# Kernel optimization log

Measured on AMD Instinct MI355X. Metric: run time of the kernel, lower is better.

## Reference

```python
"""Hybrid decoder layer: parallel forgetting-attention (FoX) and sliding-window GQA with attention sinks + ALiBi,
merged by per-channel sigmoid gates (Griffin-style), Mamba-style SiLU gate per branch, adaLN conditioning,
DeepNorm post-normalisation.

Inputs:  x (BATCH, SEQ, D_MODEL) float32, c (BATCH, D_MODEL) float32, per-layer parameters with leading DEPTH axis.
Output:  (BATCH, SEQ, D_MODEL).
"""
import jax, jax.numpy as jnp
from jax import lax
import numpy as np

D_MODEL = 2048
BATCH = 1
SEQ = 8192
DEPTH = 1

FOX_HEADS = 8
FOX_HEAD_DIM = 128
FOX_WIDTH = FOX_HEADS * FOX_HEAD_DIM
SWA_Q_HEADS = 16
SWA_KV_HEADS = 4
SWA_HEAD_DIM = 64
SWA_GROUP = SWA_Q_HEADS // SWA_KV_HEADS
SWA_WIDTH = SWA_Q_HEADS * SWA_HEAD_DIM
SWA_KV_WIDTH = SWA_KV_HEADS * SWA_HEAD_DIM
WINDOW = 128
Q_BLOCK = 128
LN_EPS = 1e-5
NEG_INF = -1e30
DEEPNORM_ALPHA = (2.0 * DEPTH) ** 0.25
DEEPNORM_BETA = (8.0 * DEPTH) ** -0.25

_SPLIT_SIZES = (FOX_WIDTH, FOX_WIDTH, FOX_WIDTH, FOX_HEADS,
                SWA_WIDTH, SWA_KV_WIDTH, SWA_KV_WIDTH,
                FOX_WIDTH, SWA_WIDTH,
                D_MODEL, D_MODEL)
IN_WIDTH = sum(_SPLIT_SIZES)
SPLIT_IDX = tuple(int(v) for v in np.cumsum(_SPLIT_SIZES)[:-1])


def _layer_norm(x):
    xf = x.astype(jnp.float32)
    mu = jnp.mean(xf, axis=-1, keepdims=True)
    var = jnp.mean(jnp.square(xf - mu), axis=-1, keepdims=True)
    return ((xf - mu) * lax.rsqrt(var + LN_EPS)).astype(x.dtype)


def _forgetting_attention(q, k, v, fgate_logit, b_f):
    B, S, H, Dh = q.shape
    log_f = jax.nn.log_sigmoid(fgate_logit.astype(jnp.float32) + b_f.astype(jnp.float32))
    cum = jnp.cumsum(log_f, axis=1)
    cum_k = cum.transpose(0, 2, 1)[:, :, None, :]
    nb = S // Q_BLOCK
    qb = q.reshape(B, nb, Q_BLOCK, H, Dh).transpose(1, 0, 2, 3, 4)
    cqb = cum.reshape(B, nb, Q_BLOCK, H).transpose(1, 0, 2, 3)
    qpos = jnp.arange(S, dtype=jnp.int32).reshape(nb, Q_BLOCK)
    kpos = jnp.arange(S, dtype=jnp.int32)
    scale = Dh ** -0.5

    def block(args):
        qi, ci, pi = args
        s = jnp.einsum('bqhd,bkhd->bhqk', qi, k).astype(jnp.float32) * scale
        s = s + ci.transpose(0, 2, 1)[..., None] - cum_k
        mask = kpos[None, :] <= pi[:, None]
        s = jnp.where(mask[None, None], s, NEG_INF)
        p = jax.nn.softmax(s, axis=-1).astype(v.dtype)
        return jnp.einsum('bhqk,bkhd->bqhd', p, v)

    out = lax.map(block, (qb, cqb, qpos))
    return out.transpose(1, 0, 2, 3, 4).reshape(B, S, H * Dh)


def _sliding_window_attention(q, k, v, sinks):
    B, S, HQ, d = q.shape
    nb = S // WINDOW
    qb = q.reshape(B, nb, WINDOW, SWA_KV_HEADS, SWA_GROUP, d)
    kb = k.reshape(B, nb, WINDOW, SWA_KV_HEADS, d)
    vb = v.reshape(B, nb, WINDOW, SWA_KV_HEADS, d)
    pad = ((0, 0), (1, 0), (0, 0), (0, 0), (0, 0))
    kk = jnp.concatenate([jnp.pad(kb, pad)[:, :-1], kb], axis=2)
    vv = jnp.concatenate([jnp.pad(vb, pad)[:, :-1], vb], axis=2)
    s = jnp.einsum('bnqhgd,bnkhd->bnhgqk', qb, kk).astype(jnp.float32) * (d ** -0.5)
    i = jnp.arange(WINDOW, dtype=jnp.int32)[:, None]
    j = jnp.arange(2 * WINDOW, dtype=jnp.int32)[None, :]
    dist = (i - j + WINDOW)
    n = jnp.arange(nb, dtype=jnp.int32)[:, None, None]
    kpos_abs = n * WINDOW - WINDOW + j[None]
    valid = (dist[None] >= 0) & (dist[None] < WINDOW) & (kpos_abs >= 0)
    slopes = 2.0 ** (-8.0 * (jnp.arange(HQ, dtype=jnp.float32) + 1.0) / HQ)
    slopes = slopes.reshape(SWA_KV_HEADS, SWA_GROUP)
    s = s - slopes[:, :, None, None] * dist.astype(jnp.float32)
    s = jnp.where(valid[None, :, None, None], s, NEG_INF)
    sink = jnp.broadcast_to(sinks.astype(jnp.float32).reshape(SWA_KV_HEADS, SWA_GROUP)[:, :, None, None],
                            s.shape[:-1] + (1,))
    p = jax.nn.softmax(jnp.concatenate([s, sink], axis=-1), axis=-1)[..., :-1].astype(v.dtype)
    out = jnp.einsum('bnhgqk,bnkhd->bnqhgd', p, vv)
    return out.reshape(B, S, HQ * d)


def setup_inputs(seed: int = 0) -> dict:
    key = jax.random.key(seed)
    ks = jax.random.split(key, 13)
    f32 = jnp.float32
    nrm = lambda k, shape, s: jax.random.normal(k, shape, f32) * s
    x = nrm(ks[0], (BATCH, SEQ, D_MODEL), 1.0)
    c = nrm(ks[1], (BATCH, D_MODEL), 1.0)
    w_ada = nrm(ks[2], (DEPTH, D_MODEL, 3 * D_MODEL), 0.5 * D_MODEL ** -0.5)
    b_ada = nrm(ks[3], (DEPTH, 3 * D_MODEL), 0.02)
    w_in = nrm(ks[4], (DEPTH, D_MODEL, IN_WIDTH), D_MODEL ** -0.5)
    b_f = jnp.linspace(2.0, 7.0, FOX_HEADS, dtype=f32)[None, :] + nrm(ks[5], (DEPTH, FOX_HEADS), 0.1)
    attn_sinks = nrm(ks[6], (DEPTH, SWA_Q_HEADS), 1.0)
    w_br_fox = nrm(ks[7], (DEPTH, FOX_WIDTH, D_MODEL), DEEPNORM_BETA * FOX_WIDTH ** -0.5)
    w_br_swa = nrm(ks[8], (DEPTH, SWA_WIDTH, D_MODEL), DEEPNORM_BETA * SWA_WIDTH ** -0.5)
    w_out = nrm(ks[9], (DEPTH, D_MODEL, D_MODEL), DEEPNORM_BETA * D_MODEL ** -0.5)
    ln_g = 1.0 + nrm(ks[10], (DEPTH, D_MODEL), 0.02)
    ln_b = nrm(ks[11], (DEPTH, D_MODEL), 0.02)
    return {"x": x, "c": c, "w_ada": w_ada, "b_ada": b_ada, "w_in": w_in, "b_f": b_f,
            "attn_sinks": attn_sinks, "w_br_fox": w_br_fox, "w_br_swa": w_br_swa,
            "w_out": w_out, "ln_g": ln_g, "ln_b": ln_b}


def reference(x, c, w_ada, b_ada, w_in, b_f, attn_sinks, w_br_fox, w_br_swa, w_out, ln_g, ln_b):
    B, S, D = x.shape
    for l in range(DEPTH):
        ada = c @ w_ada[l] + b_ada[l]
        shift, scale, gate = jnp.split(ada, 3, axis=-1)
        h = _layer_norm(x) * (1.0 + scale[:, None, :]) + shift[:, None, :]
        proj = h @ w_in[l]
        (fq, fk, fv, flog, sq, sk, sv, g_fox, g_swa, m_fox, m_swa) = jnp.split(proj, SPLIT_IDX, axis=-1)
        o_fox = _forgetting_attention(fq.reshape(B, S, FOX_HEADS, FOX_HEAD_DIM),
                                      fk.reshape(B, S, FOX_HEADS, FOX_HEAD_DIM),
                                      fv.reshape(B, S, FOX_HEADS, FOX_HEAD_DIM),
                                      flog, b_f[l])
        o_swa = _sliding_window_attention(sq.reshape(B, S, SWA_Q_HEADS, SWA_HEAD_DIM),
                                          sk.reshape(B, S, SWA_KV_HEADS, SWA_HEAD_DIM),
                                          sv.reshape(B, S, SWA_KV_HEADS, SWA_HEAD_DIM),
                                          attn_sinks[l])
        y_fox = (o_fox * jax.nn.silu(g_fox)) @ w_br_fox[l]
        y_swa = (o_swa * jax.nn.silu(g_swa)) @ w_br_swa[l]
        merged = jax.nn.sigmoid(m_fox) * y_fox + jax.nn.sigmoid(m_swa) * y_swa
        sub = merged @ w_out[l]
        z = DEEPNORM_ALPHA * x + gate[:, None, :] * sub
        x = _layer_norm(z) * ln_g[l] + ln_b[l]
    return x
```

## Files before the change

### kernel.hip

```cpp
#include <hip/hip_runtime.h>
#include <hip/hip_cooperative_groups.h>
#include <cstdio>
#include <cstdint>
#include <cmath>
namespace cg = cooperative_groups;
namespace pg8 {
#define PG8_LAS __attribute__((address_space(3)))
typedef unsigned short bf16_t;
typedef short bf16x8 __attribute__((ext_vector_type(8)));
typedef float f32x4 __attribute__((ext_vector_type(4)));
typedef unsigned u32x4 __attribute__((ext_vector_type(4)));
constexpr int BM = 256, BK = 64, HALF = 128, HTB = HALF * BK * 2  , STAGE_BYTES = 8 * HTB, NXCD = 8, WGM = 8;

__host__ __device__ __forceinline__ int lds_byte(int r, int c) { const int st = (r >> 4) * 2 + (c >> 5), rr = r & 15, cc = c & 31, ob = rr * 64 + cc * 2; return st * 1024 + (ob ^ (((ob >> 9) & 1) << 5)); }
__host__ __device__ __forceinline__ void stage_rc(int b, int& R, int& C) { const int st = b / 1024, sb = b % 1024, swz = sb ^ (((sb >> 9) & 1) << 5); R = (st >> 1) * 16 + swz / 64; C = (st & 1) * 32 + (swz % 64) / 2; }
__host__ __device__ __forceinline__ int perm32(int rho) { const int n = rho >> 4, i = rho & 15; return 8 * (i >> 2) + 4 * n + (i & 3); }

struct Unit { int pm, pn; };
struct Gemm { const bf16_t* A; const bf16_t* Bt; int M, N, K; };

struct StaticOrder {
    int nM, nN, nwg, G, c;
    __host__ __device__ void init(int M, int N, int G_, int c_) { nM = M / BM; nN = N / BM; nwg = nM * nN; G = G_; c = c_; }
    __host__ __device__ bool next(int i, Unit& u) const {
// ... 89 lines not shown
#pragma unroll
        for (int bj = 0; bj < 2; ++bj) { const int c = col0 + bj * HALF;
            const f32x4 g0 = *(const f32x4*)(gate + c), g1 = *(const f32x4*)(gate + c + 4);
#pragma unroll
            for (int ai = 0; ai < 2; ++ai)
#pragma unroll
                for (int m = 0; m < 4; ++m) { const size_t r = (size_t)(row0 + ai * HALF + m * 16);
                    const float* xp = x + r * 2048 + c; const f32x4 x0 = *(const f32x4*)xp, x1 = *(const f32x4*)(xp + 4);
                    const f32x4 v0 = x0 * alpha + g0 * acc[ai][bj][m][0], v1 = x1 * alpha + g1 * acc[ai][bj][m][1];
                    float* zp = z + r * 2048 + c; *(f32x4*)zp = v0; *(f32x4*)(zp + 4) = v1;
                    asm volatile("" ::: "memory"); } }
    }
};

template <class Epi, class Sched, bool ALIGN_EPI = false, bool SP2 = false>
__device__ __forceinline__ void gemm_phase(PG8_LAS unsigned char* lds, const Gemm g, const Sched& S, const Epi& E) {
    const int tid = threadIdx.x, wid = __builtin_amdgcn_readfirstlane(tid >> 6), lane = tid & 63, wr = wid >> 2, wc = wid & 3, fr = lane & 15, fq = lane >> 4;
    const int K = g.K, nt = K / BK;
    unsigned voffA[2], voffB[2];
#pragma unroll
    for (int i = 0; i < 2; ++i) { int R, C; stage_rc(tid * 16 + i * 8192, R, C); const int Rb = Epi::PERM ? ((R & ~31) + perm32(R & 31)) : R;
        voffA[i] = (unsigned)(R * K + C) * 2u; voffB[i] = (unsigned)(Rb * K + C) * 2u; }
    const size_t kstep = (size_t)(BK * 2);
    const size_t hstep = (size_t)HALF * K * 2;
    const size_t tstep = 2 * hstep;
    const unsigned ldsw = (unsigned)wid * 1024u;
    const int aoff = lds_byte(wr * 64 + fr, fq * 8), boff = lds_byte(wc * 32 + fr, fq * 8);
#define PG8_SA(b, h) (((b) * 2 + (h)) * HTB)
#define PG8_SB(b, h) ((4 + (b) * 2 + (h)) * HTB)
#define PG8_STAGE(bufoff, gbase, voff) do { _Pragma("unroll") for (int _i = 0; _i < 2; ++_i) \
        __builtin_amdgcn_global_load_lds((const unsigned*)((const char*)(gbase) + (voff)[_i]), (PG8_LAS unsigned*)(lds + (bufoff) + ldsw + _i * 8192), 16, 0, 0); } while (0)
#define PG8_LDA(dst, b, h) do { _Pragma("unroll") for (int m = 0; m < 4; ++m) _Pragma("unroll") for (int k = 0; k < 2; ++k) dst[m][k] = *(const PG8_LAS bf16x8*)(lds + PG8_SA(b, h) + aoff + m * 2048 + k * 1024); } while (0)
#define PG8_LDB(dst, b, h) do { _Pragma("unroll") for (int n = 0; n < 2; ++n) _Pragma("unroll") for (int k = 0; k < 2; ++k) dst[n][k] = *(const PG8_LAS bf16x8*)(lds + PG8_SB(b, h) + boff + n * 2048 + k * 1024); } while (0)
#define PG8_MMA(ai, bj, At, Bt) do { __builtin_amdgcn_s_setprio(1); _Pragma("unroll") for (int m = 0; m < 4; ++m) _Pragma("unroll") for (int n = 0; n < 2; ++n) _Pragma("unroll") for (int k = 0; k < 2; ++k) \
        acc[ai][bj][m][n] = __builtin_amdgcn_mfma_f32_16x16x32_bf16(Bt[n][k], At[m][k], acc[ai][bj][m][n], 0, 0, 0); __builtin_amdgcn_s_setprio(0); } while (0)
#define PG8_WAIT_V(n) asm volatile("s_waitcnt vmcnt(" #n ")" ::: "memory")
#define PG8_WAIT_L(n) asm volatile("s_waitcnt lgkmcnt(" #n ")" ::: "memory")
#define PG8_BAR __builtin_amdgcn_s_barrier()
#define PG8_SCHED __builtin_amdgcn_sched_barrier(0)
    Unit cur, nxt; int ui = 0;
    if (!S.next(0, cur)) return;
    f32x4 acc[2][2][4][2];
#pragma unroll
    for (int a = 0; a < 2; ++a)
#pragma unroll
        for (int b = 0; b < 2; ++b)
#pragma unroll
            for (int m = 0; m < 4; ++m)
#pragma unroll
                for (int n = 0; n < 2; ++n) acc[a][b][m][n] = (f32x4){0.f, 0.f, 0.f, 0.f};
    bf16x8 At[4][2], B0[2][2], B1[2][2];
    const char* cA = (const char*)g.A + (size_t)cur.pm * tstep; const char* cB = (const char*)g.Bt + (size_t)cur.pn * tstep;
    S.a_ready(cur);
    if constexpr (SP2) {
        PG8_STAGE(PG8_SB(0, 0), cB, voffB); PG8_STAGE(PG8_SB(0, 1), cB + hstep, voffB); PG8_STAGE(PG8_SA(0, 0), cA, voffA); PG8_STAGE(PG8_SA(0, 1), cA + hstep, voffA);
        if (wr == 1) PG8_BAR;
        PG8_WAIT_V(2); PG8_BAR;
        PG8_STAGE(PG8_SB(1, 0), cB + kstep, voffB); PG8_STAGE(PG8_SA(1, 0), cA + kstep, voffA); PG8_STAGE(PG8_SB(1, 1), cB + hstep + kstep, voffB);
        PG8_WAIT_V(6); PG8_BAR;
    } else {
        PG8_STAGE(PG8_SB(0, 0), cB, voffB); PG8_STAGE(PG8_SA(0, 0), cA, voffA); PG8_STAGE(PG8_SB(0, 1), cB + hstep, voffB); PG8_STAGE(PG8_SA(0, 1), cA + hstep, voffA);
        if (wr == 1) PG8_BAR;
        PG8_WAIT_V(4); PG8_BAR;
        PG8_STAGE(PG8_SB(1, 0), cB + kstep, voffB); PG8_STAGE(PG8_SA(1, 0), cA + kstep, voffA); PG8_STAGE(PG8_SB(1, 1), cB + hstep + kstep, voffB);
        PG8_WAIT_V(6); PG8_BAR;
    }
    for (;;) {
        const bool has_next = S.next(ui + 1, nxt);
        const char* nA = has_next ? (const char*)g.A + (size_t)nxt.pm * tstep : cA; const char* nB = has_next ? (const char*)g.Bt + (size_t)nxt.pn * tstep : cB;
        for (int t = 0; t < nt; t += 2) {
            const bool last = (t == nt - 2);
            const char* a1 = cA + (size_t)(t + 1) * kstep;
            const char* a2 = last ? nA : cA + (size_t)(t + 2) * kstep; const char* b2 = last ? nB : cB + (size_t)(t + 2) * kstep;
            const char* a3 = a2 + kstep; const char* b3 = b2 + kstep;
            if (last && has_next) S.a_ready(nxt);
            if constexpr (SP2) {
            PG8_LDB(B0, 0, 0); PG8_LDB(B1, 0, 1); PG8_SCHED; PG8_LDA(At, 0, 0); PG8_STAGE(PG8_SA(1, 1), a1 + hstep, voffA);
            PG8_WAIT_V(8); PG8_WAIT_L(0); PG8_BAR; PG8_MMA(0, 0, At, B0); PG8_MMA(0, 1, At, B1); PG8_BAR; PG8_SCHED;
            PG8_LDA(At, 0, 1); PG8_STAGE(PG8_SB(0, 0), b2, voffB); PG8_STAGE(PG8_SB(0, 1), b2 + hstep, voffB); PG8_STAGE(PG8_SA(0, 0), a2, voffA);
            PG8_WAIT_V(8); PG8_WAIT_L(0); PG8_BAR; PG8_MMA(1, 0, At, B0); PG8_MMA(1, 1, At, B1); PG8_BAR; PG8_SCHED;
            PG8_LDB(B0, 1, 0); PG8_LDB(B1, 1, 1); PG8_SCHED; PG8_LDA(At, 1, 0); PG8_STAGE(PG8_SA(0, 1), a2 + hstep, voffA);
            PG8_WAIT_V(8); PG8_WAIT_L(0); PG8_BAR; PG8_MMA(0, 0, At, B0); PG8_MMA(0, 1, At, B1); PG8_BAR; PG8_SCHED;
            PG8_LDA(At, 1, 1); PG8_STAGE(PG8_SB(1, 0), b3, voffB); PG8_STAGE(PG8_SB(1, 1), b3 + hstep, voffB); PG8_STAGE(PG8_SA(1, 0), a3, voffA);
            PG8_WAIT_V(8); PG8_WAIT_L(0); PG8_BAR; PG8_MMA(1, 0, At, B0); PG8_MMA(1, 1, At, B1); PG8_BAR; PG8_SCHED;
            } else {
            PG8_LDB(B0, 0, 0); PG8_SCHED; PG8_LDA(At, 0, 0); PG8_STAGE(PG8_SA(1, 1), a1 + hstep, voffA);
            PG8_WAIT_L(8); PG8_BAR; PG8_WAIT_L(0); PG8_MMA(0, 0, At, B0); PG8_BAR; PG8_SCHED;
            PG8_LDB(B1, 0, 1); PG8_STAGE(PG8_SB(0, 0), b2, voffB);
            PG8_BAR; PG8_WAIT_L(0); PG8_MMA(0, 1, At, B1); PG8_BAR;
            PG8_LDA(At, 0, 1); PG8_STAGE(PG8_SA(0, 0), a2, voffA);
            PG8_BAR; PG8_WAIT_L(0); PG8_MMA(1, 0, At, B0); PG8_BAR; PG8_SCHED;
            PG8_STAGE(PG8_SB(0, 1), b2 + hstep, voffB);
            PG8_WAIT_V(6); PG8_BAR; PG8_MMA(1, 1, At, B1); PG8_BAR;
            PG8_LDB(B0, 1, 0); PG8_SCHED; PG8_LDA(At, 1, 0); PG8_STAGE(PG8_SA(0, 1), a2 + hstep, voffA);
            PG8_WAIT_L(8); PG8_BAR; PG8_WAIT_L(0); PG8_MMA(0, 0, At, B0); PG8_BAR; PG8_SCHED;
            PG8_LDB(B1, 1, 1); PG8_STAGE(PG8_SB(1, 0), b3, voffB);
            PG8_BAR; PG8_WAIT_L(0); PG8_MMA(0, 1, At, B1); PG8_BAR;
            PG8_LDA(At, 1, 1); PG8_STAGE(PG8_SA(1, 0), a3, voffA);
            PG8_BAR; PG8_WAIT_L(0); PG8_MMA(1, 0, At, B0); PG8_BAR; PG8_SCHED;
            PG8_STAGE(PG8_SB(1, 1), b3 + hstep, voffB);
            PG8_WAIT_V(6); PG8_BAR; PG8_MMA(1, 1, At, B1); PG8_BAR;
            }
        }
        if constexpr (ALIGN_EPI) { if (wr == 0) PG8_BAR; }
        if constexpr (!Epi::AFTER_DRAIN) { E(acc, cur, wr, wc, fr, fq); S.done(cur); }
        if (!has_next) break;
#pragma unroll
        for (int a = 0; a < 2; ++a)
#pragma unroll
            for (int b = 0; b < 2; ++b)
#pragma unroll
                for (int m = 0; m < 4; ++m)
#pragma unroll
                    for (int n = 0; n < 2; ++n) acc[a][b][m][n] = (f32x4){0.f, 0.f, 0.f, 0.f};
        cur = nxt; cA = nA; cB = nB; ++ui;
        if constexpr (ALIGN_EPI) { if (wr == 1) PG8_BAR; }
    }
    PG8_WAIT_V(0);
    if constexpr (!ALIGN_EPI) { if (wr == 0) PG8_BAR; }
    PG8_BAR;
    if constexpr (Epi::AFTER_DRAIN) { E.fused(acc, cur, wr, wc, fr, fq, lds, wid, lane); S.done(cur); }
#undef PG8_SA
#undef PG8_SB
#undef PG8_STAGE
#undef PG8_LDA
#undef PG8_LDB
#undef PG8_MMA
#undef PG8_WAIT_V
#undef PG8_WAIT_L
#undef PG8_BAR
#undef PG8_SCHED
}
}

#define GAS __attribute__((address_space(1)))
#define LAS __attribute__((address_space(3)))
typedef unsigned short bf16;
typedef unsigned v4u __attribute__((ext_vector_type(4)));
typedef unsigned v2u __attribute__((ext_vector_type(2)));
typedef float f32x4 __attribute__((ext_vector_type(4)));
typedef short bf16x8 __attribute__((ext_vector_type(8)));
typedef float f32x16 __attribute__((ext_vector_type(16)));
#define LDS_WAIT() asm volatile("s_waitcnt lgkmcnt(0)" ::: "memory")

constexpr int SEQ = 8192, DM = 2048, NIN = 10760, NWAVES = 8, NTHREADS = 512;
constexpr int LDP = pg8::LDP;
constexpr float LN_EPS = 1e-5f;
constexpr float LOG2E = 1.4426950408889634f;
constexpr float DN_ALPHA = 1.189207115002721f;
constexpr float NEG_BIG = -1e30f;

constexpr size_t MiB = 1u << 20;
constexpr size_t WS_ADA = 0;
constexpr size_t WS_LOGF = 64 * 1024;
constexpr size_t WS_CUM = WS_LOGF + 256 * 1024;
constexpr size_t WS_WIN_T = 1 * MiB;
constexpr size_t WS_WBF_T = 44 * MiB;
constexpr size_t WS_WBS_T = 48 * MiB;
constexpr size_t WS_WOUT_T = 52 * MiB;
constexpr size_t WS_H = 64 * MiB;
constexpr size_t WS_PROJ = 96 * MiB;
constexpr size_t WS_AF = 264 * MiB;
constexpr size_t WS_AS = 280 * MiB;
constexpr size_t WS_END = 296 * MiB;

constexpr int LDS_BYTES = 147456;

__device__ __forceinline__ unsigned f2bf(float f) { unsigned u = __builtin_bit_cast(unsigned, f); return (u + 0x7fffu + ((u >> 16) & 1u)) >> 16; }
__device__ __forceinline__ unsigned pk2(float lo, float hi) { return f2bf(lo) | (f2bf(hi) << 16); }
__device__ __forceinline__ float bf2f(bf16 v) { return __builtin_bit_cast(float, (unsigned)v << 16); }
__device__ __forceinline__ float wave_sum(float v) {
#pragma unroll
    for (int o = 1; o < 64; o <<= 1) v += __shfl_xor(v, o);
    return v;
}
__device__ __forceinline__ float wave_max(float v) {
#pragma unroll
    for (int o = 1; o < 64; o <<= 1) v = fmaxf(v, __shfl_xor(v, o));
    return v;
}

struct Args { const float* in[12]; float* out; unsigned char* ws; int ph_lo, ph_hi; };

__device__ __forceinline__ void p0_transpose_item(const float* W, int K, int ldw, int N, bf16* WT, LAS float* scr, int item, int lane) {
    const int nblk = N / 32, kb = item / nblk, nb = item % nblk, k0 = 64 * kb, n0 = 32 * nb;
#pragma unroll 8
    for (int i = 0; i < 32; ++i) { const int kk = 2 * i + (lane >> 5); scr[kk * 33 + (lane & 31)] = W[(size_t)(k0 + kk) * ldw + n0 + (lane & 31)]; }
    LDS_WAIT(); asm volatile("" ::: "memory");
    const int c = lane & 7;
#pragma unroll
    for (int j = 0; j < 4; ++j) { const int n = (lane >> 3) + 8 * j; const LAS float* s = scr + (8 * c) * 33 + n;
        v4u o; o.x = pk2(s[0 * 33], s[1 * 33]); o.y = pk2(s[2 * 33], s[3 * 33]); o.z = pk2(s[4 * 33], s[5 * 33]); o.w = pk2(s[6 * 33], s[7 * 33]);
        *(v4u*)(WT + (size_t)(n0 + n) * K + k0 + 8 * c) = o; }
    LDS_WAIT(); asm volatile("" ::: "memory");
}

__device__ __forceinline__ void phase0(const Args& a, LAS unsigned char* lds) {
    const int tid = threadIdx.x, lane = tid & 63, wave = tid >> 6, G = gridDim.x;
    const float* c = a.in[1]; const float* w_ada = a.in[2]; const float* b_ada = a.in[3];
    float* ada = (float*)(a.ws + WS_ADA);
    LAS float* red = (LAS float*)lds;
    for (int cb = blockIdx.x; cb < 256; cb += G) {
        const int c4 = tid % 6, ks = tid / 6;
        f32x4 acc = {0.f, 0.f, 0.f, 0.f};
        if (ks < 85) {
            for (int k = ks; k < DM; k += 85) { const f32x4 w = *(const f32x4*)(w_ada + (size_t)k * 6144 + 24 * cb + 4 * c4); acc += w * c[k]; }
            *(LAS f32x4*)(red + ks * 24 + 4 * c4) = acc;
        }
        __syncthreads();
        if (tid < 24) { float s = 0.f; for (int i = 0; i < 85; ++i) s += red[i * 24 + tid]; ada[24 * cb + tid] = s + b_ada[24 * cb + tid]; }
        __syncthreads();
    }
    LAS float* scr = (LAS float*)(lds + wave * 16384);
    const int gw = blockIdx.x * NWAVES + wave, NGW = G * NWAVES;
    const float* w_in = a.in[4];
    constexpr int I_A = (DM / 64) * (3072 / 32), I_B = (DM / 64) * (7680 / 32), I_F = (1024 / 64) * (DM / 32), I_O = (DM / 64) * (DM / 32);
    constexpr int NITEMS = I_A + I_B + 2 * I_F + I_O;
    bf16* win_t = (bf16*)(a.ws + WS_WIN_T);
    for (int it = gw; it < NITEMS; it += NGW) {
        int r = it;
        if (r < I_A) { p0_transpose_item(w_in, DM, NIN, 3072, win_t, scr, r, lane); continue; } r -= I_A;
        if (r < I_B) { p0_transpose_item(w_in + 3080, DM, NIN, 7680, win_t + (size_t)3072 * DM, scr, r, lane); continue; } r -= I_B;
        if (r < I_F) { p0_transpose_item(a.in[7], 1024, DM, DM, (bf16*)(a.ws + WS_WBF_T), scr, r, lane); continue; } r -= I_F;
        if (r < I_F) { p0_transpose_item(a.in[8], 1024, DM, DM, (bf16*)(a.ws + WS_WBS_T), scr, r, lane); continue; } r -= I_F;
        p0_transpose_item(a.in[9], DM, DM, DM, (bf16*)(a.ws + WS_WOUT_T), scr, r, lane);
    }
}

__device__ __forceinline__ void phase1(const Args& a, LAS unsigned char* lds) {
    const int tid = threadIdx.x, lane = tid & 63, wave = tid >> 6, G = gridDim.x;
    const float* x = a.in[0]; const float* w_in = a.in[4]; const float* b_f = a.in[5];
    const float* ada = (const float*)(a.ws + WS_ADA);
    bf16* H = (bf16*)(a.ws + WS_H);
    float* logf_ = (float*)(a.ws + WS_LOGF);
    LAS f32x4* w8 = (LAS f32x4*)lds;
    for (int i = tid; i < 4096; i += NTHREADS) { const int k = i >> 1, half = i & 1; const int l = (k >> 2) & 63, e = k & 3, j = k >> 8;
        w8[((half * 4 + e) * 8 + j) * 64 + l] = *(const f32x4*)(w_in + (size_t)k * NIN + 3072 + 4 * half); }
    __syncthreads();
    const int gw = blockIdx.x * NWAVES + wave, NGW = G * NWAVES;
    for (int m = gw; m < SEQ; m += NGW) {
        const f32x4* xr = (const f32x4*)(x + (size_t)m * DM) + lane;
        f32x4 v[8]; float s = 0.f;
#pragma unroll
        for (int j = 0; j < 8; ++j) { v[j] = xr[64 * j]; s += (v[j].x + v[j].y) + (v[j].z + v[j].w); }
        const float mean = wave_sum(s) * (1.f / DM); float s2 = 0.f;
#pragma unroll
        for (int j = 0; j < 8; ++j) { v[j] = v[j] - mean; s2 += (v[j].x * v[j].x + v[j].y * v[j].y) + (v[j].z * v[j].z + v[j].w * v[j].w); }
        const float rstd = 1.f / sqrtf(wave_sum(s2) * (1.f / DM) + LN_EPS);
        f32x4 al = {0.f, 0.f, 0.f, 0.f}, ah = {0.f, 0.f, 0.f, 0.f};
        v2u* o8 = (v2u*)(H + (size_t)m * DM) + lane;
#pragma unroll
        for (int j = 0; j < 8; ++j) {
            asm volatile("" ::: "memory");
            const f32x4 sh = *((const f32x4*)ada + lane + 64 * j), sc = *((const f32x4*)(ada + DM) + lane + 64 * j);
            const f32x4 hv = v[j] * rstd * (sc + 1.0f) + sh;
            v2u o; o.x = pk2(hv.x, hv.y); o.y = pk2(hv.z, hv.w); o8[64 * j] = o;
#pragma unroll
            for (int e = 0; e < 4; ++e) { const f32x4 wl = w8[((0 + e) * 8 + j) * 64 + lane], wh = w8[((4 + e) * 8 + j) * 64 + lane]; al += wl * hv[e]; ah += wh * hv[e]; }
        }
        float r8[8] = {al.x, al.y, al.z, al.w, ah.x, ah.y, ah.z, ah.w};
#pragma unroll
        for (int hh = 0; hh < 8; ++hh) r8[hh] = wave_sum(r8[hh]);
        if (lane < 8) { float t = r8[0];
#pragma unroll
            for (int hh = 1; hh < 8; ++hh) t = (lane == hh) ? r8[hh] : t;
            const float xx = t + b_f[lane];
            logf_[lane * SEQ + m] = fminf(xx, 0.f) - log1pf(expf(-fabsf(xx))); }
    }
}

__device__ __forceinline__ void scan_head(const Args& a, LAS unsigned char* lds, int h) {
    const int tid = threadIdx.x;
    const float* src = (const float*)(a.ws + WS_LOGF) + (size_t)h * SEQ + 16 * tid;
    float* dst = (float*)(a.ws + WS_CUM) + (size_t)h * SEQ + 16 * tid;
    LAS float* tot = (LAS float*)lds;
    float v[16];
#pragma unroll
    for (int i = 0; i < 4; ++i) { const f32x4 t = *((const f32x4*)src + i); v[4 * i] = t.x; v[4 * i + 1] = t.y; v[4 * i + 2] = t.z; v[4 * i + 3] = t.w; }
#pragma unroll
    for (int i = 1; i < 16; ++i) v[i] += v[i - 1];
    tot[tid] = v[15];
    __syncthreads();
    float base = 0.f;
    for (int i = 0; i < tid; ++i) base += tot[i];
#pragma unroll
    for (int i = 0; i < 4; ++i) { f32x4 t = {v[4 * i] + base, v[4 * i + 1] + base, v[4 * i + 2] + base, v[4 * i + 3] + base}; *((f32x4*)dst + i) = t; }
    __syncthreads();
}

template <bool FOX>
__device__ __forceinline__ void naive_attn(const Args& a, LAS unsigned char* lds) {
    constexpr int D = FOX ? 128 : 64, NH = FOX ? 8 : 16;
    const int tid = threadIdx.x, lane = tid & 63, wave = tid >> 6, G = gridDim.x;
    const bf16* P = (const bf16*)(a.ws + WS_PROJ);
    const float* cum = (const float*)(a.ws + WS_CUM);
    const float* sinks = a.in[6];
    bf16* O = (bf16*)(a.ws + (FOX ? WS_AF : WS_AS));
    LAS float* qs = (LAS float*)(lds + wave * 1024);
    LAS float* ps = qs + 128;
    const int gw = blockIdx.x * NWAVES + wave, NGW = G * NWAVES;
    for (int row = gw; row < SEQ * NH; row += NGW) {
        const int t = row / NH, h = row % NH;
        const int cq = (FOX ? pg8::C_FQ : pg8::C_SQ) + h * D;
        const int ck = FOX ? (pg8::C_FK + h * D) : (pg8::C_SK + (h >> 2) * D);
        const int cv = FOX ? (pg8::C_FV + h * D) : (pg8::C_SV + (h >> 2) * D);
        const int cg = (FOX ? pg8::C_GF : pg8::C_GS) + h * D;
        if (FOX) { qs[2 * lane] = bf2f(P[(size_t)t * LDP + cq + 2 * lane]); qs[2 * lane + 1] = bf2f(P[(size_t)t * LDP + cq + 2 * lane + 1]); }
        else qs[lane] = bf2f(P[(size_t)t * LDP + cq + lane]);
        LDS_WAIT();
        const float Ft = FOX ? cum[h * SEQ + t] : 0.f;
        const float slope2 = FOX ? 0.f : exp2f(-8.0f * (float)(h + 1) / 16.0f) * LOG2E;
        const int lo = FOX ? 0 : (t - 127 > 0 ? t - 127 : 0);
        float mrun = NEG_BIG, l = 0.f, o0 = 0.f, o1 = 0.f;
        for (int s0 = lo; s0 <= t; s0 += 64) {
            const int s = s0 + lane; const bool valid = s <= t;
            float xv = NEG_BIG;
            if (valid) { const bf16* kr = P + (size_t)s * LDP + ck; float dot = 0.f;
                for (int d = 0; d < D; d += 8) { const v4u kk = *(const v4u*)(kr + d);
                    dot += qs[d] * pg8::bf_lo(kk.x) + qs[d + 1] * pg8::bf_hi(kk.x) + qs[d + 2] * pg8::bf_lo(kk.y) + qs[d + 3] * pg8::bf_hi(kk.y)
                         + qs[d + 4] * pg8::bf_lo(kk.z) + qs[d + 5] * pg8::bf_hi(kk.z) + qs[d + 6] * pg8::bf_lo(kk.w) + qs[d + 7] * pg8::bf_hi(kk.w); }
                xv = FOX ? dot + (Ft - cum[h * SEQ + s]) * LOG2E : dot - slope2 * (float)(t - s); }
            const float mx = wave_max(xv), mnew = fmaxf(mrun, mx), alpha = exp2f(mrun - mnew);
            const float p = valid ? exp2f(xv - mnew) : 0.f;
            l = l * alpha + wave_sum(p); o0 *= alpha; o1 *= alpha; mrun = mnew;
            ps[lane] = p; LDS_WAIT();
            const int nj = (t - s0 + 1) < 64 ? (t - s0 + 1) : 64;
            for (int j = 0; j < nj; ++j) { const float pj = ps[j]; const bf16* vr = P + (size_t)(s0 + j) * LDP + cv;
                if (FOX) { const unsigned vv = *(const unsigned*)(vr + 2 * lane); o0 += pj * pg8::bf_lo(vv); o1 += pj * pg8::bf_hi(vv); }
                else o0 += pj * bf2f(vr[lane]); }
            LDS_WAIT();
        }
        if (!FOX) l += exp2f(sinks[h] * LOG2E - mrun);
        const float inv = 1.f / l;
        if (FOX) { const unsigned gg = *(const unsigned*)(P + (size_t)t * LDP + cg + 2 * lane);
            *(unsigned*)(O + (size_t)t * 1024 + h * D + 2 * lane) = pk2(o0 * inv * pg8::bf_lo(gg), o1 * inv * pg8::bf_hi(gg)); }
        else O[(size_t)t * 1024 + h * D + lane] = (bf16)f2bf(o0 * inv * bf2f(P[(size_t)t * LDP + cg + lane]));
    }
}

__device__ __forceinline__ void phase_ln_out(const Args& a) {
    const int tid = threadIdx.x, lane = tid & 63, wave = tid >> 6, G = gridDim.x;
    const float* lng = a.in[10]; const float* lnb = a.in[11];
    const int gw = blockIdx.x * NWAVES + wave, NGW = G * NWAVES;
    for (int m = gw; m < SEQ; m += NGW) {
        f32x4* zr = (f32x4*)(a.out + (size_t)m * DM) + lane;
        f32x4 v[8]; float s = 0.f;
#pragma unroll
        for (int j = 0; j < 8; ++j) { v[j] = zr[64 * j]; s += (v[j].x + v[j].y) + (v[j].z + v[j].w); }
        const float mean = wave_sum(s) * (1.f / DM); float s2 = 0.f;
#pragma unroll
        for (int j = 0; j < 8; ++j) { v[j] = v[j] - mean; s2 += (v[j].x * v[j].x + v[j].y * v[j].y) + (v[j].z * v[j].z + v[j].w * v[j].w); }
        const float rstd = 1.f / sqrtf(wave_sum(s2) * (1.f / DM) + LN_EPS);
#pragma unroll
        for (int j = 0; j < 8; ++j) { const f32x4 g = *((const f32x4*)lng + lane + 64 * j), b = *((const f32x4*)lnb + lane + 64 * j); zr[64 * j] = v[j] * rstd * g + b; }
    }
}


typedef short s16x4 __attribute__((ext_vector_type(4)));
typedef short v4i16_t __attribute__((ext_vector_type(4)));
typedef float f32x2_t __attribute__((ext_vector_type(2)));
typedef __bf16 bf16x2_t __attribute__((ext_vector_type(2)));
#define MFMA32(a, b, c) __builtin_amdgcn_mfma_f32_32x32x16_bf16((a), (b), (c), 0, 0, 0)
__device__ __forceinline__ s16x4 vtr(LAS const unsigned char* p) { return __builtin_bit_cast(s16x4, __builtin_amdgcn_ds_read_tr16_b64_v4i16((LAS v4i16_t*)p)); }
__device__ __forceinline__ unsigned cvtpk(float lo, float hi) { f32x2_t v = {lo, hi}; bf16x2_t b = __builtin_convertvector(v, bf16x2_t); return __builtin_bit_cast(unsigned, b); }
__device__ __forceinline__ float xor32_max(float v) { auto rr = __builtin_amdgcn_permlane32_swap(__float_as_uint(v), __float_as_uint(v), false, false); return fmaxf(__uint_as_float(rr[0]), __uint_as_float(rr[1])); }
__device__ __forceinline__ float xor32_sum(float v) { auto rr = __builtin_amdgcn_permlane32_swap(__float_as_uint(v), __float_as_uint(v), false, false); return __uint_as_float(rr[0]) + __uint_as_float(rr[1]); }
__device__ __forceinline__ int crow(int i, int h) { return (i & 3) + 8 * (i >> 2) + 4 * h; }

template <bool FOX> struct AC {
    static constexpr int D = FOX ? 128 : 64, NDS = D / 16, NDB = D / 32;
    static constexpr int KSTR = D * 2 + 16, VSTR = FOX ? 320 : 192;
    static constexpr int OFF_K = 0, OFF_V = 128 * KSTR, OFF_B = OFF_V + 128 * VSTR, END = OFF_B + 512;
    static constexpr int CPR = D / 8, NCH = 128 * CPR / NTHREADS;
    static constexpr int W = FOX ? (1 << 30) : 128;
};

template <bool FOX>
__device__ __forceinline__ bool attn_tileA(LAS const unsigned char* Kb, LAS const float* Bb,
                                           const bf16x8 (&qf)[AC<FOX>::NDS], f32x16 (&oT)[AC<FOX>::NDB], float& m, float& l, bf16x8 (&pf)[2][2],
                                           int ka, int ta, int lane, float slope2) {
    typedef AC<FOX> C;
    const int dmax = ta + 31 - ka, dmin = ta - ka - 63;
    if (dmax < 0 || dmin >= C::W) return false;
    const bool need_mask = (dmin < 0) || (dmax >= C::W);
    const int r = lane & 31, h = lane >> 5;
    f32x16 s0, s1;
    if (FOX) {
#pragma unroll
        for (int g4 = 0; g4 < 4; ++g4) { const f32x4 b0 = *(LAS const f32x4*)(Bb + 8 * g4 + 4 * h), b1 = *(LAS const f32x4*)(Bb + 32 + 8 * g4 + 4 * h);
#pragma unroll
            for (int e = 0; e < 4; ++e) { s0[4 * g4 + e] = b0[e]; s1[4 * g4 + e] = b1[e]; } }
    } else {
#pragma unroll
        for (int i = 0; i < 16; ++i) { s0[i] = 0.f; s1[i] = 0.f; }
    }
    LAS const unsigned char* kp = Kb + r * C::KSTR + h * 16;
#pragma unroll
    for (int ds = 0; ds < C::NDS; ++ds) {
        const bf16x8 k0 = *(LAS const bf16x8*)(kp + ds * 32), k1 = *(LAS const bf16x8*)(kp + 32 * C::KSTR + ds * 32);
        s0 = MFMA32(k0, qf[ds], s0); s1 = MFMA32(k1, qf[ds], s1);
    }
    const int tl = ta + r - ka;
    if (!FOX) {
#pragma unroll
        for (int i = 0; i < 16; ++i) { const float d0 = (float)(tl - crow(i, h)); s0[i] -= slope2 * d0; s1[i] -= slope2 * (d0 - 32.f); }
    }
    if (need_mask) {
#pragma unroll
        for (int i = 0; i < 16; ++i) { const int d0 = tl - crow(i, h), d1 = d0 - 32;
            if (d0 < 0 || d0 >= C::W) s0[i] = -1e30f;
            if (d1 < 0 || d1 >= C::W) s1[i] = -1e30f; }
    }
    float mx = fmaxf(s0[0], s1[0]);
#pragma unroll
    for (int i = 1; i < 16; ++i) mx = fmaxf(mx, fmaxf(s0[i], s1[i]));
    mx = xor32_max(mx);
    const float mnew = fmaxf(m, mx), alpha = __builtin_amdgcn_exp2f(m - mnew);
    m = mnew;
    float ps = 0.f;
#pragma unroll
    for (int i = 0; i < 16; ++i) { s0[i] = __builtin_amdgcn_exp2f(s0[i] - mnew); s1[i] = __builtin_amdgcn_exp2f(s1[i] - mnew); ps += s0[i] + s1[i]; }
    l = l * alpha + ps;
#pragma unroll
    for (int db = 0; db < C::NDB; ++db) oT[db] = oT[db] * alpha;
#pragma unroll
    for (int s = 0; s < 2; ++s) {
        v4u a, b;
        a.x = cvtpk(s0[8 * s], s0[8 * s + 1]); a.y = cvtpk(s0[8 * s + 2], s0[8 * s + 3]); a.z = cvtpk(s0[8 * s + 4], s0[8 * s + 5]); a.w = cvtpk(s0[8 * s + 6], s0[8 * s + 7]);
        b.x = cvtpk(s1[8 * s], s1[8 * s + 1]); b.y = cvtpk(s1[8 * s + 2], s1[8 * s + 3]); b.z = cvtpk(s1[8 * s + 4], s1[8 * s + 5]); b.w = cvtpk(s1[8 * s + 6], s1[8 * s + 7]);
        pf[0][s] = __builtin_bit_cast(bf16x8, a); pf[1][s] = __builtin_bit_cast(bf16x8, b);
    }
    return true;
}
template <bool FOX>
__device__ __forceinline__ void attn_tileB(LAS const unsigned char* Vb, f32x16 (&oT)[AC<FOX>::NDB], const bf16x8 (&pf)[2][2], int lane) {
    typedef AC<FOX> C;
    const int h = lane >> 5;
    const int i16 = lane & 15, qq = i16 >> 2, pp = i16 & 3, blk = (lane >> 4) & 1;
    LAS const unsigned char* vp = Vb + (4 * h + qq) * C::VSTR + (16 * blk + 4 * pp) * 2;
#pragma unroll
    for (int db = 0; db < C::NDB; ++db)
#pragma unroll
        for (int b = 0; b < 2; ++b)
#pragma unroll
            for (int s = 0; s < 2; ++s) {
                const s16x4 lo = vtr(vp + (32 * b + 16 * s) * C::VSTR + 64 * db), hi = vtr(vp + (32 * b + 16 * s + 8) * C::VSTR + 64 * db);
                const bf16x8 va = __builtin_shufflevector(lo, hi, 0, 1, 2, 3, 4, 5, 6, 7);
                oT[db] = MFMA32(va, pf[b][s], oT[db]);
            }
}

template <bool FOX>
__device__ __forceinline__ void stage_load(v4u (&kr)[AC<FOX>::NCH], v4u (&vr)[AC<FOX>::NCH], const bf16* Pk, const bf16* Pv, int key0, int tid) {
    typedef AC<FOX> C;
#pragma unroll
    for (int i = 0; i < C::NCH; ++i) { const int c = tid + NTHREADS * i, row = c / C::CPR, ch = c % C::CPR; const size_t off = (size_t)(key0 + row) * LDP + ch * 8;
        kr[i] = *(const v4u*)(Pk + off); vr[i] = *(const v4u*)(Pv + off); }
}
template <bool FOX>
__device__ __forceinline__ void stage_store(const v4u (&kr)[AC<FOX>::NCH], const v4u (&vr)[AC<FOX>::NCH], LAS unsigned char* lds, int tid) {
    typedef AC<FOX> C;
#pragma unroll
    for (int i = 0; i < C::NCH; ++i) { const int c = tid + NTHREADS * i, row = c / C::CPR, ch = c % C::CPR;
        *(LAS v4u*)(lds + C::OFF_K + row * C::KSTR + ch * 16) = kr[i]; *(LAS v4u*)(lds + C::OFF_V + row * C::VSTR + ch * 16) = vr[i]; }
}

__device__ __forceinline__ void fox_unit(const Args& a, LAS unsigned char* lds, int hd, int qb) {
    typedef AC<true> C;
    const int tid = threadIdx.x, lane = tid & 63, wave = __builtin_amdgcn_readfirstlane(tid >> 6), rg = wave & 3, g = wave >> 2;
    const int r = lane & 31, hh = lane >> 5;
    const bf16* P = (const bf16*)(a.ws + WS_PROJ);
    const bf16* Pq = P + pg8::C_FQ + hd * 128; const bf16* Pk = P + pg8::C_FK + hd * 128; const bf16* Pv = P + pg8::C_FV + hd * 128; const bf16* Pg = P + pg8::C_GF + hd * 128;
    const float* cumh = (const float*)(a.ws + WS_CUM) + (size_t)hd * SEQ;
    bf16* O = (bf16*)(a.ws + WS_AF);
    const int q0 = 128 * qb, tq = q0 + 32 * rg + r;
    bf16x8 qf[C::NDS];
#pragma unroll
    for (int ds = 0; ds < C::NDS; ++ds) qf[ds] = *(const bf16x8*)(Pq + (size_t)tq * LDP + ds * 16 + hh * 8);
    const float Fq0 = cumh[q0];
    f32x16 oT[C::NDB];
#pragma unroll
    for (int db = 0; db < C::NDB; ++db)
#pragma unroll
        for (int i = 0; i < 16; ++i) oT[db][i] = 0.f;
    float m = -1e20f, l = 0.f;
    v4u kr[C::NCH], vr[C::NCH]; float breg = 0.f;
    stage_load<true>(kr, vr, Pk, Pv, 0, tid); if (tid < 128) breg = cumh[tid];
    LAS float* ldsB = (LAS float*)(lds + C::OFF_B);
    for (int s = 0; s <= qb; ++s) {
        __syncthreads();
        stage_store<true>(kr, vr, lds, tid); if (tid < 128) ldsB[tid] = (Fq0 - breg) * LOG2E;
        __syncthreads();
        bf16x8 pf[2][2];
        const bool act = attn_tileA<true>(lds + C::OFF_K + 64 * g * C::KSTR, ldsB + 64 * g, qf, oT, m, l, pf, 128 * s + 64 * g, q0 + 32 * rg, lane, 0.f);
        if (s < qb) { stage_load<true>(kr, vr, Pk, Pv, 128 * (s + 1), tid); if (tid < 128) breg = cumh[128 * (s + 1) + tid]; }
        if (act) attn_tileB<true>(lds + C::OFF_V + 64 * g * C::VSTR, oT, pf, lane);
    }
    __syncthreads();
    LAS float* mg = (LAS float*)lds + rg * (66 * 64) + lane;
    if (g == 1) {
#pragma unroll
        for (int db = 0; db < C::NDB; ++db)
#pragma unroll
            for (int i = 0; i < 16; ++i) mg[(db * 16 + i) * 64] = oT[db][i];
        mg[64 * 64] = m; mg[65 * 64] = l;
    }
    __syncthreads();
    if (g == 0) {
        const float m1 = mg[64 * 64], l1 = mg[65 * 64], mt = fmaxf(m, m1), a0 = __builtin_amdgcn_exp2f(m - mt), a1 = __builtin_amdgcn_exp2f(m1 - mt);
        const float inv = 1.0f / xor32_sum(a0 * l + a1 * l1);
        const float s0 = a0 * inv, s1 = a1 * inv;
#pragma unroll
        for (int db = 0; db < C::NDB; ++db)
#pragma unroll
            for (int g4 = 0; g4 < 4; ++g4) { const int d = 32 * db + 8 * g4 + 4 * hh;
                asm volatile("" ::: "memory");
                const v2u gg = *(const v2u*)(Pg + (size_t)tq * LDP + d);
                const float o0 = (s0 * oT[db][4 * g4] + s1 * mg[(db * 16 + 4 * g4) * 64]) * pg8::bf_lo(gg.x), o1 = (s0 * oT[db][4 * g4 + 1] + s1 * mg[(db * 16 + 4 * g4 + 1) * 64]) * pg8::bf_hi(gg.x);
                const float o2 = (s0 * oT[db][4 * g4 + 2] + s1 * mg[(db * 16 + 4 * g4 + 2) * 64]) * pg8::bf_lo(gg.y), o3 = (s0 * oT[db][4 * g4 + 3] + s1 * mg[(db * 16 + 4 * g4 + 3) * 64]) * pg8::bf_hi(gg.y);
                v2u w; w.x = cvtpk(o0, o1); w.y = cvtpk(o2, o3);
                *(v2u*)(O + (size_t)tq * 1024 + hd * 128 + d) = w; }
    }
}

__device__ __forceinline__ void swa_unit(const Args& a, LAS unsigned char* lds, int nb, int hp) {
    typedef AC<false> C;
    const int tid = threadIdx.x, lane = tid & 63, wave = __builtin_amdgcn_readfirstlane(tid >> 6), rg = wave & 3, g = wave >> 2;
    const int r = lane & 31, hh = lane >> 5;
    const int head = 2 * hp + g, kvh = hp >> 1;
    const bf16* P = (const bf16*)(a.ws + WS_PROJ);
    const bf16* Pq = P + pg8::C_SQ + head * 64; const bf16* Pk = P + pg8::C_SK + kvh * 64; const bf16* Pv = P + pg8::C_SV + kvh * 64; const bf16* Pg = P + pg8::C_GS + head * 64;
    bf16* O = (bf16*)(a.ws + WS_AS);
    const int q0 = 128 * nb, tq = q0 + 32 * rg + r;
    const float slope2 = exp2f(-8.0f * (float)(head + 1) / 16.0f) * LOG2E;
    bf16x8 qf[C::NDS];
#pragma unroll
    for (int ds = 0; ds < C::NDS; ++ds) qf[ds] = *(const bf16x8*)(Pq + (size_t)tq * LDP + ds * 16 + hh * 8);
    f32x16 oT[C::NDB];
#pragma unroll
    for (int db = 0; db < C::NDB; ++db)
#pragma unroll
        for (int i = 0; i < 16; ++i) oT[db][i] = 0.f;
    float m = -1e20f, l = 0.f;
    v4u kr[C::NCH], vr[C::NCH];
    const int sfirst = nb > 0 ? nb - 1 : 0;
    stage_load<false>(kr, vr, Pk, Pv, 128 * sfirst, tid);
    for (int s = sfirst; s <= nb; ++s) {
        __syncthreads();
        stage_store<false>(kr, vr, lds, tid);
        __syncthreads();
        if (s < nb) stage_load<false>(kr, vr, Pk, Pv, 128 * (s + 1), tid);
#pragma unroll 1
        for (int jt = 0; jt < 2; ++jt)
        { bf16x8 pf[2][2];
            if (attn_tileA<false>(lds + C::OFF_K + 64 * jt * C::KSTR, nullptr, qf, oT, m, l, pf, 128 * s + 64 * jt, q0 + 32 * rg, lane, slope2))
                attn_tileB<false>(lds + C::OFF_V + 64 * jt * C::VSTR, oT, pf, lane); }
    }
    const float inv = 1.0f / (xor32_sum(l) + __builtin_amdgcn_exp2f(a.in[6][head] * LOG2E - m));
#pragma unroll
    for (int db = 0; db < C::NDB; ++db)
#pragma unroll
        for (int g4 = 0; g4 < 4; ++g4) { const int d = 32 * db + 8 * g4 + 4 * hh;
            const v2u gg = *(const v2u*)(Pg + (size_t)tq * LDP + d);
            const float o0 = oT[db][4 * g4] * inv * pg8::bf_lo(gg.x), o1 = oT[db][4 * g4 + 1] * inv * pg8::bf_hi(gg.x), o2 = oT[db][4 * g4 + 2] * inv * pg8::bf_lo(gg.y), o3 = oT[db][4 * g4 + 3] * inv * pg8::bf_hi(gg.y);
            v2u w; w.x = cvtpk(o0, o1); w.y = cvtpk(o2, o3);
            *(v2u*)(O + (size_t)tq * 1024 + head * 64 + d) = w; }
}

#ifndef ATTN_FOX_FAST
#define ATTN_FOX_FAST 1
#endif
#ifndef ATTN_SWA_FAST
#define ATTN_SWA_FAST 1
#endif
__device__ __forceinline__ void phase_attn(const Args& a, LAS unsigned char* lds) {
    const int G = gridDim.x;
#if ATTN_FOX_FAST
    for (int p = blockIdx.x; p < 256; p += G) { const int hd = p & 7, j = p >> 3;
#pragma unroll 1
        for (int k = 0; k < 2; ++k) fox_unit(a, lds, hd, k ? j : 63 - j); }
#else
    naive_attn<true>(a, lds);
#endif
    __syncthreads();
#if ATTN_SWA_FAST
    for (int u = blockIdx.x; u < 512; u += G) { const int hp = u & 7, nb = u >> 3; swa_unit(a, lds, nb, hp); }
#else
    naive_attn<false>(a, lds);
#endif
}

constexpr int N_PHASES = 7;
__global__ void __launch_bounds__(NTHREADS) fwd_megakernel(Args args) {
    extern __shared__ __attribute__((aligned(16))) unsigned char lds_raw[];
    LAS unsigned char* lds = (LAS unsigned char*)lds_raw;
    cg::grid_group grid = cg::this_grid();
    const int lo = args.ph_lo, hi = args.ph_hi;
    const bool one = (lo == 0 && hi == N_PHASES);
#define IN(k) (lo <= (k) && (k) < hi)
#define SEAM() do { if (one) grid.sync(); } while (0)
    unsigned char* ws = args.ws;
    if (IN(0)) { phase0(args, lds); SEAM(); }
    if (IN(1)) { phase1(args, lds); SEAM(); }
    if (IN(2)) {
        if (blockIdx.x < 8) scan_head(args, lds, blockIdx.x);
        pg8::Gemm g{(const pg8::bf16_t*)(ws + WS_H), (const pg8::bf16_t*)(ws + WS_WIN_T), SEQ, LDP, DM};
        pg8::StaticOrder S; S.init(SEQ, LDP, gridDim.x, (int)blockIdx.x);
        pg8::EpiProj E{(pg8::bf16_t*)(ws + WS_PROJ)};
        pg8::gemm_phase<pg8::EpiProj, pg8::StaticOrder, true, true>(lds, g, S, E);
        SEAM();
    }
    if (IN(3)) { phase_attn(args, lds); SEAM(); }
    if (IN(4)) {
        pg8::StaticOrder S; S.init(SEQ, DM, gridDim.x, (int)blockIdx.x);
        { pg8::Gemm g{(const pg8::bf16_t*)(ws + WS_AF), (const pg8::bf16_t*)(ws + WS_WBF_T), SEQ, DM, 1024};
          pg8::EpiPartial E{args.out, (const pg8::bf16_t*)(ws + WS_PROJ) + pg8::C_MF};
          pg8::gemm_phase<pg8::EpiPartial, pg8::StaticOrder, true, true>(lds, g, S, E); }
        __syncthreads();
        { pg8::Gemm g{(const pg8::bf16_t*)(ws + WS_AS), (const pg8::bf16_t*)(ws + WS_WBS_T), SEQ, DM, 1024};
          pg8::EpiMerge E{args.out, (const pg8::bf16_t*)(ws + WS_PROJ) + pg8::C_MS, (pg8::bf16_t*)(ws + WS_H)};
          pg8::gemm_phase<pg8::EpiMerge, pg8::StaticOrder, true, true>(lds, g, S, E); }
        SEAM();
    }
    if (IN(5)) {
        pg8::StaticOrder S; S.init(SEQ, DM, gridDim.x, (int)blockIdx.x);
        pg8::Gemm g{(const pg8::bf16_t*)(ws + WS_H), (const pg8::bf16_t*)(ws + WS_WOUT_T), SEQ, DM, DM};
        pg8::EpiZ E{args.in[0], (const float*)(ws + WS_ADA) + 2 * DM, args.out, DN_ALPHA};
        pg8::gemm_phase<pg8::EpiZ, pg8::StaticOrder, true, true>(lds, g, S, E);
        SEAM();
    }
    if (IN(6)) { phase_ln_out(args); }
#undef IN
#undef SEAM
}

#ifndef MK_N_LAUNCHES
#define MK_N_LAUNCHES 1
#endif
extern "C" void kernel_launch(void* const* d_in, const int* in_sizes, int n_in, void* d_out, int out_size, void* d_ws, size_t ws_size, hipStream_t stream) {
    static int grid = 0;
    if (grid == 0) {
        if (n_in != 12 || out_size != SEQ * DM || ws_size < WS_END) { fprintf(stderr, "kernel_launch: unexpected shapes (n_in %d out %d ws %zu)\n", n_in, out_size, ws_size); grid = -1; return; }
        int dev = 0, cus = 0, per_cu = 0;
        hipGetDevice(&dev);
        hipDeviceGetAttribute(&cus, hipDeviceAttributeMultiprocessorCount, dev);
        if (hipFuncSetAttribute((const void*)fwd_megakernel, hipFuncAttributeMaxDynamicSharedMemorySize, LDS_BYTES) != hipSuccess) { fprintf(stderr, "kernel_launch: hipFuncSetAttribute failed\n"); grid = -1; return; }
        if (hipOccupancyMaxActiveBlocksPerMultiprocessor(&per_cu, (const void*)fwd_megakernel, NTHREADS, LDS_BYTES) != hipSuccess || per_cu < 1) { fprintf(stderr, "kernel_launch: occupancy query says %d\n", per_cu); per_cu = 1; }
        (void)hipGetLastError();
        grid = cus * (per_cu > 1 ? 1 : per_cu);
        fprintf(stderr, "kernel_launch: grid %d (cus %d per_cu %d)\n", grid, cus, per_cu);
    }
    if (grid < 0) return;
    Args a{};
    for (int i = 0; i < 12; ++i) a.in[i] = (const float*)d_in[i];
    a.out = (float*)d_out; a.ws = (unsigned char*)d_ws;
#if MK_N_LAUNCHES == 1
    a.ph_lo = 0; a.ph_hi = N_PHASES;
    void* kargs[] = {&a};
    hipError_t e = hipLaunchCooperativeKernel((const void*)fwd_megakernel, dim3(grid), dim3(NTHREADS), kargs, LDS_BYTES, stream);
    if (e != hipSuccess) fprintf(stderr, "cooperative launch failed: %s (grid %d)\n", hipGetErrorString(e), grid);
#else
    for (int p = 0; p < N_PHASES; ++p) { a.ph_lo = p; a.ph_hi = p + 1; hipLaunchKernelGGL(fwd_megakernel, dim3(grid), dim3(NTHREADS), LDS_BYTES, stream, a); }
#endif
}
```

Measured before the change: 1.021 ms.

## Replace cooperative grid.sync with hierarchical per-XCD atomic barrier

Swaps the cooperative-groups grid.sync between phases for a custom two-level barrier. Blocks first arrive on a counter for their own XCD, and the last arrival on each XCD then synchronises across XCDs through a top-level counter. The aim is to cut the cost of grid-wide synchronisation by keeping most atomic traffic local to each XCD. It adds a memset of the barrier area before every launch, spin loops with timeout escapes, and a risk to memory-ordering correctness. A probe option that repeats a launch is also added to the multi-launch path.

```diff
diff --git a/kernel.hip b/kernel.hip
--- a/kernel.hip
+++ b/kernel.hip
@@ -265,6 +265,7 @@
 
 constexpr size_t MiB = 1u << 20;
 constexpr size_t WS_ADA = 0;
+constexpr size_t WS_BAR = 32 * 1024, WS_BAR_BYTES = 16 * 1024;
 constexpr size_t WS_LOGF = 64 * 1024;
 constexpr size_t WS_CUM = WS_LOGF + 256 * 1024;
 constexpr size_t WS_WIN_T = 1 * MiB;
@@ -277,7 +278,7 @@
 constexpr size_t WS_AS = 280 * MiB;
 constexpr size_t WS_END = 296 * MiB;
 
-constexpr int LDS_BYTES = 147456;
+constexpr int LDS_BYTES = 147456, LDS_MISC_OFF = LDS_BYTES - 64;
 
 __device__ __forceinline__ unsigned f2bf(float f) { unsigned u = __builtin_bit_cast(unsigned, f); return (u + 0x7fffu + ((u >> 16) & 1u)) >> 16; }
 __device__ __forceinline__ unsigned pk2(float lo, float hi) { return f2bf(lo) | (f2bf(hi) << 16); }
@@ -469,6 +470,74 @@
     }
 }
 
+#define XB_TMO      128
+#define XB_XCNT(j)  (256  + 64 * (j))
+#define XB_XSUB(j)  (1280 + 64 * (j))
+#define XB_XGEN(j)  (2304 + 64 * (j))
+#define XB_TOP      3328
+#define XB_TOPGEN   3392
+#define XCD_BAR_WORDS 3456
+#define XB_SPIN_CAP (1u << 18)
+
+__device__ __forceinline__ unsigned xb_ld(unsigned* p)              { return __hip_atomic_load(p, __ATOMIC_RELAXED, __HIP_MEMORY_SCOPE_AGENT); }
+__device__ __forceinline__ unsigned xb_add(unsigned* p, unsigned v) { return __hip_atomic_fetch_add(p, v, __ATOMIC_RELAXED, __HIP_MEMORY_SCOPE_AGENT); }
+__device__ __forceinline__ unsigned xb_xcc_id() { return (unsigned)__builtin_amdgcn_s_getreg((3 << 11) | 20) & 0xFu; }
+#define XB_SPIN(cond, bar) do { unsigned _sp = 0; while (cond) { __builtin_amdgcn_s_sleep(1); \
+    if ((++_sp & 255u) == 0u) { if (xb_ld(&(bar)[XB_TMO])) break; if (_sp > XB_SPIN_CAP) { atomicAdd(&(bar)[XB_TMO], 1u); break; } } } } while (0)
+
+struct XcdBarrier {
+    unsigned* bar; unsigned x;
+    volatile LAS unsigned* st;
+};
+
+__device__ __forceinline__ XcdBarrier xcd_barrier_post(unsigned* bar, volatile LAS unsigned* st) {
+    XcdBarrier b; b.bar = bar; b.x = xb_xcc_id(); b.st = st;
+    if (threadIdx.x == 0) (void)xb_add(&bar[XB_XCNT(b.x)], 1u);
+    return b;
+}
+__device__ __forceinline__ void xcd_barrier_complete(unsigned* bar, unsigned x, unsigned& nloc, unsigned& nx) {
+    const unsigned G = gridDim.x * gridDim.y * gridDim.z;
+    unsigned sum, cnt, mine, sp = 0u;
+    for (;;) {
+        sum = 0u; cnt = 0u; mine = 0u;
+#pragma unroll
+        for (unsigned j = 0; j < 16; ++j) { const unsigned c = xb_ld(&bar[XB_XCNT(j)]); sum += c; cnt += (c > 0u) ? 1u : 0u; mine = (j == x) ? c : mine; }
+        if (sum == G) break;
+        __builtin_amdgcn_s_sleep(1);
+        if ((++sp & 255u) == 0u) { if (xb_ld(&bar[XB_TMO])) break; if (sp > XB_SPIN_CAP) { atomicAdd(&bar[XB_TMO], 1u); break; } }
+    }
+    nloc = mine > 0u ? mine : 1u; nx = cnt > 0u ? cnt : 1u;
+}
+
+__device__ __forceinline__ void xcd_barrier(const XcdBarrier& b) {
+    asm volatile("s_waitcnt vmcnt(0)" ::: "memory");
+    __syncthreads();
+    if (threadIdx.x == 0) {
+        unsigned* bar = b.bar;
+        __builtin_amdgcn_s_waitcnt(0);
+        unsigned nloc = b.st[0], nx = b.st[1];
+        if (nloc == 0u) { xcd_barrier_complete(bar, b.x, nloc, nx); b.st[0] = nloc; b.st[1] = nx; }
+        const unsigned old = xb_add(&bar[XB_XSUB(b.x)], 1u);
+        const unsigned gen = old / nloc;
+        if (old + 1u == (gen + 1u) * nloc) {
+            __builtin_amdgcn_fence(__ATOMIC_RELEASE, "agent");
+            asm volatile("s_waitcnt vmcnt(0)" ::: "memory");
+            const unsigned og = xb_add(&bar[XB_TOP], 1u);
+            const unsigned tg = og / nx;
+            if (og + 1u == (tg + 1u) * nx) xb_add(&bar[XB_TOPGEN], 1u);
+            else XB_SPIN(xb_ld(&bar[XB_TOPGEN]) == tg, bar);
+            __builtin_amdgcn_fence(__ATOMIC_ACQUIRE, "agent");
+            xb_add(&bar[XB_XGEN(b.x)], 1u);
+            asm volatile("s_waitcnt vmcnt(0)" ::: "memory");
+        } else {
+            XB_SPIN(xb_ld(&bar[XB_XGEN(b.x)]) == gen, bar);
+            __builtin_amdgcn_fence(__ATOMIC_ACQUIRE, "agent");
+            asm volatile("s_waitcnt vmcnt(0)" ::: "memory");
+        }
+    }
+    __syncthreads();
+}
+
 
 typedef short s16x4 __attribute__((ext_vector_type(4)));
 typedef short v4i16_t __attribute__((ext_vector_type(4)));
@@ -711,10 +780,16 @@
     cg::grid_group grid = cg::this_grid();
     const int lo = args.ph_lo, hi = args.ph_hi;
     const bool one = (lo == 0 && hi == N_PHASES);
+    unsigned char* ws = args.ws;
+    volatile LAS unsigned* misc = (volatile LAS unsigned*)(lds + LDS_MISC_OFF);
+    if (threadIdx.x < 16) misc[threadIdx.x] = 0u;
+    __syncthreads();
+    XcdBarrier bar; bar.bar = (unsigned*)(ws + WS_BAR); bar.x = 0; bar.st = misc;
+    if (one) bar = xcd_barrier_post((unsigned*)(ws + WS_BAR), misc);
 #define IN(k) (lo <= (k) && (k) < hi)
-#define SEAM() do { if (one) grid.sync(); } while (0)
-    unsigned char* ws = args.ws;
-    if (IN(0)) { phase0(args, lds); SEAM(); }
+#define SEAM_CG() do { if (one) grid.sync(); } while (0)
+#define SEAM() do { if (one) xcd_barrier(bar); } while (0)
+    if (IN(0)) { phase0(args, lds); SEAM_CG(); }
     if (IN(1)) { phase1(args, lds); SEAM(); }
     if (IN(2)) {
         if (blockIdx.x < 8) scan_head(args, lds, blockIdx.x);
@@ -746,6 +821,7 @@
     if (IN(6)) { phase_ln_out(args); }
 #undef IN
 #undef SEAM
+#undef SEAM_CG
 }
 
 #ifndef MK_N_LAUNCHES
@@ -769,11 +845,16 @@
     for (int i = 0; i < 12; ++i) a.in[i] = (const float*)d_in[i];
     a.out = (float*)d_out; a.ws = (unsigned char*)d_ws;
 #if MK_N_LAUNCHES == 1
+    if (hipMemsetAsync((char*)d_ws + WS_BAR, 0, WS_BAR_BYTES, stream) != hipSuccess) { fprintf(stderr, "kernel_launch: memset failed\n"); return; }
     a.ph_lo = 0; a.ph_hi = N_PHASES;
     void* kargs[] = {&a};
     hipError_t e = hipLaunchCooperativeKernel((const void*)fwd_megakernel, dim3(grid), dim3(NTHREADS), kargs, LDS_BYTES, stream);
     if (e != hipSuccess) fprintf(stderr, "cooperative launch failed: %s (grid %d)\n", hipGetErrorString(e), grid);
 #else
-    for (int p = 0; p < N_PHASES; ++p) { a.ph_lo = p; a.ph_hi = p + 1; hipLaunchKernelGGL(fwd_megakernel, dim3(grid), dim3(NTHREADS), LDS_BYTES, stream, a); }
+#ifndef PROBE_REP
+#define PROBE_REP -1
 #endif
-}
+    for (int p = 0; p < N_PHASES; ++p) { a.ph_lo = p; a.ph_hi = p + 1;
+        for (int rep = 0; rep < (p == PROBE_REP ? 2 : 1); ++rep) hipLaunchKernelGGL(fwd_megakernel, dim3(grid), dim3(NTHREADS), LDS_BYTES, stream, a); }
+#endif
+}
```

After: 897.6 us. -12.1%, faster.
